# Performance work log

Measured on AMD Instinct MI355X. Metric: run time of the kernel, lower is better.

## Reference

```python
"""Two-layer interleaved hybrid decoder trunk (causal).

Layer i uses token mixer (i mod 2): layer 0 = chunked gated DeltaNet, layer 1 = chunked
causal gMLP spatial gating. Each layer is wrapped in a macaron pair of half-step SwiGLU FFNs, and
every sub-layer uses sandwich RMSNorm:
    x = x + 0.5 * post1(FFN1(pre1(x)))
    x = x +       post2(MIX (pre2(x)))
    x = x + 0.5 * post3(FFN2(pre3(x)))
Input  x: (BATCH, SEQ, D_MODEL) float32.  Output: (BATCH, SEQ, D_MODEL).
"""
import math
import jax, jax.numpy as jnp
from jax import lax

D_MODEL = 1024
BATCH = 4
SEQ = 8192
DEPTH = 2

N_MIXERS = 2
D_FF = 2816
RMS_EPS = 1e-6
LN_EPS = 1e-5
DN_HEAD_DIM = 128
DN_HEADS = D_MODEL // DN_HEAD_DIM
DN_WIDTH = DN_HEADS * DN_HEAD_DIM
DN_CONV = 4
DN_CHUNK = 64
SG_WIDTH = 2 * D_MODEL
SG_GROUPS = 8
SG_CHUNK = 128
N_A = (DEPTH + 1) // 2
N_B = DEPTH // 2


def rmsnorm(x, g, eps=RMS_EPS):
    xf = x.astype(jnp.float32)
    y = xf * lax.rsqrt(jnp.mean(xf * xf, axis=-1, keepdims=True) + eps)
    return (y * g.astype(jnp.float32)).astype(x.dtype)


def layernorm(x, g, b, eps=LN_EPS):
    xf = x.astype(jnp.float32)
    mu = jnp.mean(xf, axis=-1, keepdims=True)
    xc = xf - mu
    y = xc * lax.rsqrt(jnp.mean(xc * xc, axis=-1, keepdims=True) + eps)
    return (y * g.astype(jnp.float32) + b.astype(jnp.float32)).astype(x.dtype)


def l2norm(x, eps=1e-6):
    return x * lax.rsqrt(jnp.sum(x * x, axis=-1, keepdims=True) + eps)


def swiglu(h, w_gate, w_up, w_down):
    return (jax.nn.silu(h @ w_gate) * (h @ w_up)) @ w_down


def causal_short_conv(x, w):
    K = w.shape[0]
    S = x.shape[1]
    xp = jnp.pad(x, ((0, 0), (K - 1, 0), (0, 0)))
    return sum(xp[:, j:j + S, :] * w[j] for j in range(K))


def gated_delta_rule(q, k, v, g, beta):
    '''Chunked gated delta rule.
    S_t = exp(g_t) S_{t-1} (I - beta_t k_t k_t^T) + beta_t k_t v_t^T (state [d_k, d_v]),
    o_t = S_t^T q_t.  q,k: [B,H,S,Dk]; v: [B,H,S,Dv]; g, beta: [B,H,S]; all float32.'''
    B, H, S, Dk = q.shape
    Dv = v.shape[-1]
    C = DN_CHUNK
    N = S // C
    q = q * (Dk ** -0.5)
    q = q.reshape(B, H, N, C, Dk)
    k = k.reshape(B, H, N, C, Dk)
    v = v.reshape(B, H, N, C, Dv)
    g = g.reshape(B, H, N, C)
    beta = beta.reshape(B, H, N, C)
    gc = jnp.cumsum(g, axis=-1)
    causal = jnp.tril(jnp.ones((C, C), dtype=bool))
    strict = jnp.tril(jnp.ones((C, C), dtype=bool), -1)
    diff = gc[..., :, None] - gc[..., None, :]
    decay = jnp.where(causal, jnp.exp(jnp.where(causal, diff, 0.0)), 0.0)
    k_beta = k * beta[..., None]
    v_beta = v * beta[..., None]
    L = jnp.where(strict, jnp.einsum('bhnid,bhnjd->bhnij', k_beta, k) * decay, 0.0)
    A = L + jnp.eye(C, dtype=jnp.float32)
    rhs = jnp.concatenate([v_beta, k_beta * jnp.exp(gc)[..., None]], axis=-1)
    sol = lax.linalg.triangular_solve(A, rhs, left_side=True, lower=True, unit_diagonal=True)
    u = sol[..., :Dv]
    w = sol[..., Dv:]
    attn = jnp.where(causal, jnp.einsum('bhnid,bhnjd->bhnij', q, k) * decay, 0.0)
    q_dec = q * jnp.exp(gc)[..., None]
    k_dec = k * jnp.exp(gc[..., -1:] - gc)[..., None]
    g_last = jnp.exp(gc[..., -1])

    def step(state, xs):
        u_i, w_i, attn_i, qd_i, kd_i, gl_i = xs
        v_new = u_i - jnp.einsum('bhck,bhkv->bhcv', w_i, state)
        o = jnp.einsum('bhck,bhkv->bhcv', qd_i, state) + jnp.einsum('bhij,bhjv->bhiv', attn_i, v_new)
        state = state * gl_i[..., None, None] + jnp.einsum('bhck,bhcv->bhkv', kd_i, v_new)
        return state, o

    xs = tuple(jnp.moveaxis(t, 2, 0) for t in (u, w, attn, q_dec, k_dec, g_last))
    s0 = jnp.zeros((B, H, Dk, Dv), jnp.float32)
    _, o = lax.scan(step, s0, xs)
    return jnp.moveaxis(o, 0, 2).reshape(B, H, S, Dv)


def gated_deltanet(h, w_in, conv_w, a_log, dt_bias, norm_g, w_out):
    B, S, _ = h.shape
    H, Dh, W = DN_HEADS, DN_HEAD_DIM, DN_WIDTH
    f32 = jnp.float32
    proj = h @ w_in
    qkv = proj[..., :3 * W]
    z = proj[..., 3 * W:4 * W]
    b_raw = proj[..., 4 * W:4 * W + H]
    a_raw = proj[..., 4 * W + H:]
    qkv = jax.nn.silu(causal_short_conv(qkv, conv_w))
    q, k, v = jnp.split(qkv, 3, axis=-1)
    to_heads = lambda t: t.reshape(B, S, H, Dh).transpose(0, 2, 1, 3).astype(f32)
    q = l2norm(to_heads(q))
    k = l2norm(to_heads(k))
    v = to_heads(v)
    beta = jax.nn.sigmoid(b_raw.astype(f32)).transpose(0, 2, 1)
    g = (-jnp.exp(a_log.astype(f32)) *
         jax.nn.softplus(a_raw.astype(f32) + dt_bias.astype(f32))).transpose(0, 2, 1)
    o = gated_delta_rule(q, k, v, g, beta).transpose(0, 2, 1, 3)
    o = rmsnorm(o, norm_g) * jax.nn.silu(z.reshape(B, S, H, Dh).astype(f32))
    return o.reshape(B, S, W).astype(h.dtype) @ w_out


def spatial_gating(h, w_in, b_in, ln_g, ln_b, w_s, b_s, w_out):
    B, S, _ = h.shape
    E, G, C = SG_WIDTH, SG_GROUPS, SG_CHUNK
    N = S // C
    zz = jax.nn.gelu(h @ w_in + b_in, approximate=False)
    u = zz[..., :E]
    v = layernorm(zz[..., E:], ln_g, ln_b)
    mask = jnp.tril(jnp.ones((C, C), dtype=bool))
    w_c = jnp.where(mask, w_s, 0.0)
    vg = v.reshape(B, N, C, G, E // G)
    mixed = jnp.einsum('gts,bnsgc->bntgc', w_c, vg) + b_s.T[None, None, :, :, None]
    return (u * mixed.reshape(B, S, E)) @ w_out


def setup_inputs(seed: int = 0) -> dict:
    key = jax.random.key(seed)
    ks = jax.random.split(key, 20)
    D, F, H, Dh, W = D_MODEL, D_FF, DN_HEADS, DN_HEAD_DIM, DN_WIDTH
    E, G, C = SG_WIDTH, SG_GROUPS, SG_CHUNK
    nrm = jax.random.normal
    x = nrm(ks[0], (BATCH, SEQ, D), jnp.float32)
    norm_g = 1.0 + 0.02 * nrm(ks[1], (DEPTH, 6, D), jnp.float32)
    ffn_w_gate = nrm(ks[2], (DEPTH, 2, D, F), jnp.float32) * D ** -0.5
    ffn_w_up = nrm(ks[3], (DEPTH, 2, D, F), jnp.float32) * D ** -0.5
    ffn_w_down = nrm(ks[4], (DEPTH, 2, F, D), jnp.float32) * F ** -0.5
    dn_w_in = nrm(ks[5], (N_A, D, 4 * W + 2 * H), jnp.float32) * D ** -0.5
    dn_conv_w = nrm(ks[6], (N_A, DN_CONV, 3 * W), jnp.float32) * DN_CONV ** -0.5
    dn_a_log = jnp.log(jax.random.uniform(ks[7], (N_A, H), jnp.float32, minval=1.0, maxval=16.0))
    dt = jnp.exp(jax.random.uniform(ks[8], (N_A, H), jnp.float32,
                                    minval=math.log(1e-3), maxval=math.log(1e-1)))
    dn_dt_bias = dt + jnp.log(-jnp.expm1(-dt))
    dn_norm_g = 1.0 + 0.02 * nrm(ks[9], (N_A, Dh), jnp.float32)
    dn_w_out = nrm(ks[10], (N_A, W, D), jnp.float32) * W ** -0.5
    sg_w_in = nrm(ks[11], (N_B, D, 2 * E), jnp.float32) * D ** -0.5
    sg_b_in = 0.02 * nrm(ks[12], (N_B, 2 * E), jnp.float32)
    sg_ln_g = 1.0 + 0.02 * nrm(ks[13], (N_B, E), jnp.float32)
    sg_ln_b = 0.02 * nrm(ks[14], (N_B, E), jnp.float32)
    sg_w_s = nrm(ks[15], (N_B, G, C, C), jnp.float32) * C ** -0.5
    sg_b_s = 1.0 + 0.02 * nrm(ks[16], (N_B, G, C), jnp.float32)
    sg_w_out = nrm(ks[17], (N_B, E, D), jnp.float32) * E ** -0.5
    return {'x': x, 'norm_g': norm_g, 'ffn_w_gate': ffn_w_gate, 'ffn_w_up': ffn_w_up,
            'ffn_w_down': ffn_w_down, 'dn_w_in': dn_w_in, 'dn_conv_w': dn_conv_w,
            'dn_a_log': dn_a_log, 'dn_dt_bias': dn_dt_bias, 'dn_norm_g': dn_norm_g,
            'dn_w_out': dn_w_out, 'sg_w_in': sg_w_in, 'sg_b_in': sg_b_in, 'sg_ln_g': sg_ln_g,
            'sg_ln_b': sg_ln_b, 'sg_w_s': sg_w_s, 'sg_b_s': sg_b_s, 'sg_w_out': sg_w_out}


def reference(x, norm_g, ffn_w_gate, ffn_w_up, ffn_w_down, dn_w_in, dn_conv_w, dn_a_log,
              dn_dt_bias, dn_norm_g, dn_w_out, sg_w_in, sg_b_in, sg_ln_g, sg_ln_b, sg_w_s,
              sg_b_s, sg_w_out):
    for i in range(DEPTH):
        ng = norm_g[i]
        h = rmsnorm(x, ng[0])
        x = x + 0.5 * rmsnorm(swiglu(h, ffn_w_gate[i, 0], ffn_w_up[i, 0], ffn_w_down[i, 0]), ng[1])
        h = rmsnorm(x, ng[2])
        j = i // N_MIXERS
        if i % N_MIXERS == 0:
            m = gated_deltanet(h, dn_w_in[j], dn_conv_w[j], dn_a_log[j], dn_dt_bias[j],
                               dn_norm_g[j], dn_w_out[j])
        else:
            m = spatial_gating(h, sg_w_in[j], sg_b_in[j], sg_ln_g[j], sg_ln_b[j], sg_w_s[j],
                               sg_b_s[j], sg_w_out[j])
        x = x + rmsnorm(m, ng[3])
        h = rmsnorm(x, ng[4])
        x = x + 0.5 * rmsnorm(swiglu(h, ffn_w_gate[i, 1], ffn_w_up[i, 1], ffn_w_down[i, 1]), ng[5])
    return x
```

## Files before the change

kernel.hip:

```cpp
#include <hip/hip_runtime.h>
#include <hip/hip_cooperative_groups.h>
#include <cstdio>
namespace cg = cooperative_groups;

#ifndef MK_ONE_LAUNCH
#define MK_ONE_LAUNCH 1
#endif

#define LAS __attribute__((address_space(3)))
typedef unsigned short bf16_t;
typedef short bf16x8 __attribute__((ext_vector_type(8)));
typedef float f32x4 __attribute__((ext_vector_type(4)));
typedef float f32x2 __attribute__((ext_vector_type(2)));
typedef unsigned u32x4 __attribute__((ext_vector_type(4)));
typedef unsigned u32x2 __attribute__((ext_vector_type(2)));

constexpr int T = 32768, DM = 1024, FF = 2816, SEQ = 8192;
constexpr int NTHR = 512;
constexpr size_t MiB = 1048576;
constexpr size_t SZ_WGU = (size_t)5632 * 1024 * 2, SZ_WD = (size_t)1024 * 2816 * 2;
constexpr size_t OFF_WGU = 0;
constexpr size_t OFF_WD = OFF_WGU + 4 * SZ_WGU;
constexpr size_t OFF_WDNIN = OFF_WD + 4 * SZ_WD;
constexpr size_t OFF_WDNOUT = OFF_WDNIN + (size_t)4352 * 1024 * 2;
// ... 193 lines not shown
                *(u32x4*)(O + (size_t)(row0 + ai * 128 + m * 16) * FF + col0) = w;
            }
    }
};
struct EpiDnIn {
    bf16_t* QKV; bf16_t* Z; float* BA; bf16_t* HALO;
    __device__ __forceinline__ void operator()(const f32x4 (&acc)[2][2][4][2], const pg8::Unit& u, int wr, int wc, int fr, int fq) const {
        const int row0 = u.pm * 256 + wr * 64 + fr;
#pragma unroll
        for (int ai = 0; ai < 2; ++ai)
#pragma unroll
            for (int m = 0; m < 4; ++m) {
                const int r = row0 + ai * 128 + m * 16;
#pragma unroll
                for (int bj = 0; bj < 2; ++bj) {
                    const int c0 = u.pn * 256 + bj * 128 + wc * 32 + 8 * fq;
                    const f32x4 v0 = acc[ai][bj][m][0], v1 = acc[ai][bj][m][1];
                    if (u.pn < 16) {
                        u32x4 w; w.x = cvt_pk_bf16(v0[0], v0[1]); w.y = cvt_pk_bf16(v0[2], v0[3]); w.z = cvt_pk_bf16(v1[0], v1[1]); w.w = cvt_pk_bf16(v1[2], v1[3]);
                        if (u.pn < 12) {
                            *(u32x4*)(QKV + (size_t)r * 3072 + c0) = w;
                            const int rl = r & 63;
                            if (rl >= 61) *(u32x4*)(HALO + ((size_t)(r >> 6) * 3 + (rl - 61)) * 3072 + c0) = w;
                        } else *(u32x4*)(Z + (size_t)r * 1024 + (c0 - 3072)) = w;
                    } else if (c0 < 4112) { *(f32x4*)(BA + (size_t)r * 16 + (c0 - 4096)) = v0; *(f32x4*)(BA + (size_t)r * 16 + (c0 - 4096) + 4) = v1; }
                }
            }
    }
};
struct EpiSgIn {
    bf16_t* U; bf16_t* V; const float* bias;
    __device__ __forceinline__ void operator()(const f32x4 (&acc)[2][2][4][2], const pg8::Unit& u, int wr, int wc, int fr, int fq) const {
        const int row0 = u.pm * 256 + wr * 64 + fr;
        bf16_t* base = u.pn < 8 ? U : V;
        const int cb = (u.pn < 8 ? u.pn : u.pn - 8) * 256;
        f32x4 bv[2][2];
#pragma unroll
        for (int bj = 0; bj < 2; ++bj)
#pragma unroll
            for (int n = 0; n < 2; ++n) bv[bj][n] = *(const f32x4*)(bias + u.pn * 256 + bj * 128 + wc * 32 + 8 * fq + 4 * n);
#pragma unroll
        for (int ai = 0; ai < 2; ++ai)
#pragma unroll
            for (int m = 0; m < 4; ++m) {
                const int r = row0 + ai * 128 + m * 16;
#pragma unroll
                for (int bj = 0; bj < 2; ++bj) {
                    const int c0 = cb + bj * 128 + wc * 32 + 8 * fq;
                    const f32x4 v0 = acc[ai][bj][m][0] + bv[bj][0], v1 = acc[ai][bj][m][1] + bv[bj][1];
                    u32x4 w; w.x = cvt_pk_bf16(gelu_f(v0[0]), gelu_f(v0[1])); w.y = cvt_pk_bf16(gelu_f(v0[2]), gelu_f(v0[3]));
                    w.z = cvt_pk_bf16(gelu_f(v1[0]), gelu_f(v1[1])); w.w = cvt_pk_bf16(gelu_f(v1[2]), gelu_f(v1[3]));
                    *(u32x4*)(base + (size_t)r * 2048 + c0) = w;
                }
            }
    }
};

template <class Epi>
__device__ __forceinline__ void run_gemm(LAS unsigned char* lds, const bf16_t* A, int lda, const bf16_t* Bt, int M, int N, int K, const Epi& E) {
    pg8::Gemm g; g.A = A; g.Bt = Bt; g.M = M; g.N = N; g.K = K; g.lda = lda;
    pg8::StaticOrder S; S.init(M, N, (int)ogdim(), obid());
    pg8::gemm_phase<Epi>(lds, g, S, E);
}

__device__ __forceinline__ void prep_weights(const Params& p, LAS unsigned char* lds) {
    LAS float* tile = (LAS float*)lds;
    const int tid = otid();
    const int total = 4 * 704 + 4 * 352 + 544 + 128 + 512 + 256;
    for (int unit = obid(); unit < total; unit += ogdim()) {
        int uu = unit, K, ldn, ncols; const float* src; bf16_t* dst; bool perm; int g2, kt;
        if (uu < 2816) { const int i = uu / 704; uu -= i * 704; K = 1024; g2 = uu >> 3; kt = uu & 7;
            const int g = 2 * g2, pn = g >> 3, bj = (g >> 2) & 1, wc = g & 3;
            src = (bj ? p.w_up : p.w_gate) + (size_t)i * 1024 * 2816 + (128 * pn + 32 * wc); ldn = 2816; ncols = 64; perm = true;
            dst = (bf16_t*)(p.ws + OFF_WGU + i * SZ_WGU);
        } else if ((uu -= 2816) < 1408) { const int i = uu / 352; uu -= i * 352; K = 2816; g2 = uu / 22; kt = uu % 22;
            src = p.w_down + (size_t)i * 2816 * 1024 + 64 * g2; ldn = 1024; ncols = 64; perm = true; dst = (bf16_t*)(p.ws + OFF_WD + i * SZ_WD);
        } else if ((uu -= 1408) < 544) { K = 1024; g2 = uu >> 3; kt = uu & 7; src = p.dn_w_in + 64 * g2; ldn = 4112; ncols = 4112 - 64 * g2; perm = true; dst = (bf16_t*)(p.ws + OFF_WDNIN);
        } else if ((uu -= 544) < 128) { K = 1024; g2 = uu >> 3; kt = uu & 7; src = p.dn_w_out + 64 * g2; ldn = 1024; ncols = 64; perm = true; dst = (bf16_t*)(p.ws + OFF_WDNOUT);
        } else if ((uu -= 128) < 512) { K = 1024; g2 = uu >> 3; kt = uu & 7; src = p.sg_w_in + 64 * g2; ldn = 4096; ncols = 64; perm = true; dst = (bf16_t*)(p.ws + OFF_WSGIN);
        } else { uu -= 512; K = 2048; g2 = uu >> 4; kt = uu & 15; src = p.sg_w_out + 64 * g2; ldn = 1024; ncols = 64; perm = true; dst = (bf16_t*)(p.ws + OFF_WSGOUT); }
        const int c4 = (tid & 15) * 4, k0 = tid >> 4, kb = kt * 128;
#pragma unroll
        for (int it = 0; it < 4; ++it) { const int k = k0 + 32 * it;
            f32x4 v = (f32x4){0.f, 0.f, 0.f, 0.f};
            if (c4 < ncols) v = *(const f32x4*)(src + (size_t)(kb + k) * ldn + c4);
            tile[k * 65 + c4] = v[0]; tile[k * 65 + c4 + 1] = v[1]; tile[k * 65 + c4 + 2] = v[2]; tile[k * 65 + c4 + 3] = v[3]; }
        __syncthreads();
#pragma unroll
        for (int it = 0; it < 2; ++it) {
            const int rho = (tid >> 4) + 32 * it, kseg = tid & 15, sc = (rho & 32) + (perm ? perm32(rho & 31) : (rho & 31));
            float v[8];
#pragma unroll
            for (int i = 0; i < 8; ++i) v[i] = tile[(kseg * 8 + i) * 65 + sc];
            u32x4 w; w.x = cvt_pk_bf16(v[0], v[1]); w.y = cvt_pk_bf16(v[2], v[3]); w.z = cvt_pk_bf16(v[4], v[5]); w.w = cvt_pk_bf16(v[6], v[7]);
            *(u32x4*)(dst + (size_t)(g2 * 64 + rho) * K + kb + kseg * 8) = w;
        }
        __syncthreads();
    }
    bf16_t* Ws = (bf16_t*)(p.ws + OFF_WS);
    for (int i = obid() * NTHR + tid; i < 8 * 128 * 128 / 2; i += ogdim() * NTHR) {
        const int e = i * 2, s = e & 127, t = (e >> 7) & 127;
        const f32x2 v = *(const f32x2*)(p.sg_w_s + e);
        ((unsigned*)Ws)[i] = cvt_pk_bf16(s <= t ? v.x : 0.f, (s + 1) <= t ? v.y : 0.f);
    }
}

__device__ __forceinline__ void phase_rowwise(const float* xin, float* xout, const bf16_t* y, const float* g_post, float coef, const float* g_pre, bf16_t* h) {
    const int tid_ = otid(), wid = tid_ >> 6, lane = tid_ & 63;
    for (int row0 = (obid() * 8 + wid) * 2; row0 < T; row0 += ogdim() * 16) {
        f32x4 xv[2][4]; u32x2 yv[2][4];
#pragma unroll
        for (int r = 0; r < 2; ++r)
#pragma unroll
            for (int i = 0; i < 4; ++i) { xv[r][i] = *(const f32x4*)(xin + (size_t)(row0 + r) * DM + i * 256 + lane * 4);
                if (y) yv[r][i] = *(const u32x2*)(y + (size_t)(row0 + r) * DM + i * 256 + lane * 4); }
        if (y) {
            float ss[2] = {0.f, 0.f}; f32x4 yf[2][4];
#pragma unroll
            for (int r = 0; r < 2; ++r)
#pragma unroll
                for (int i = 0; i < 4; ++i) { yf[r][i] = (f32x4){bf_lo(yv[r][i].x), bf_hi(yv[r][i].x), bf_lo(yv[r][i].y), bf_hi(yv[r][i].y)};
                    ss[r] += yf[r][i][0] * yf[r][i][0] + yf[r][i][1] * yf[r][i][1] + yf[r][i][2] * yf[r][i][2] + yf[r][i][3] * yf[r][i][3]; }
#pragma unroll
            for (int o = 32; o >= 1; o >>= 1) { ss[0] += __shfl_xor(ss[0], o); ss[1] += __shfl_xor(ss[1], o); }
#pragma unroll
            for (int r = 0; r < 2; ++r) { const float rs = rsqrtf(ss[r] * (1.0f / DM) + 1e-6f) * coef;
#pragma unroll
                for (int i = 0; i < 4; ++i) { const f32x4 gp = *(const f32x4*)(g_post + i * 256 + lane * 4); xv[r][i] += yf[r][i] * gp * rs; } }
        }
#pragma unroll
        for (int r = 0; r < 2; ++r)
#pragma unroll
            for (int i = 0; i < 4; ++i) *(f32x4*)(xout + (size_t)(row0 + r) * DM + i * 256 + lane * 4) = xv[r][i];
        if (g_pre) {
            float ss[2] = {0.f, 0.f};
#pragma unroll
            for (int r = 0; r < 2; ++r)
#pragma unroll
                for (int i = 0; i < 4; ++i) ss[r] += xv[r][i][0] * xv[r][i][0] + xv[r][i][1] * xv[r][i][1] + xv[r][i][2] * xv[r][i][2] + xv[r][i][3] * xv[r][i][3];
#pragma unroll
            for (int o = 32; o >= 1; o >>= 1) { ss[0] += __shfl_xor(ss[0], o); ss[1] += __shfl_xor(ss[1], o); }
#pragma unroll
            for (int r = 0; r < 2; ++r) { const float rs = rsqrtf(ss[r] * (1.0f / DM) + 1e-6f);
#pragma unroll
                for (int i = 0; i < 4; ++i) { const f32x4 gp = *(const f32x4*)(g_pre + i * 256 + lane * 4); const f32x4 hv = xv[r][i] * gp * rs;
                    u32x2 w; w.x = cvt_pk_bf16(hv[0], hv[1]); w.y = cvt_pk_bf16(hv[2], hv[3]);
                    *(u32x2*)(h + (size_t)(row0 + r) * DM + i * 256 + lane * 4) = w; } }
        }
    }
}

constexpr int QS_LD = 136, XT_LD = 72;
constexpr int L_LM = 0, L_SC = L_LM + 64 * 64 * 4, L_QS = L_SC + 5 * 64 * 4, L_KS = L_QS + 64 * QS_LD * 2, L_VS = L_KS + 64 * QS_LD * 2, L_AT = L_VS + 64 * QS_LD * 2,
              L_XT = L_AT + 64 * XT_LD * 2, L_KD = L_XT + 256 * XT_LD * 2, L_D1END = L_KD + 128 * XT_LD * 2;
static_assert(L_D1END <= 160 * 1024, "LDS");

__device__ __forceinline__ bf16x8 lds_frag(LAS unsigned char* base, int ld_elems, int r0, int k0, int fr, int fq) {
    return *(const LAS bf16x8*)(base + ((r0 + fr) * ld_elems + k0 + 8 * fq) * 2);
}

#define RELAUNDER() const int tid = otid(), wid = tid >> 6, lane = tid & 63, fr = lane & 15, fq = lane >> 4; (void)wid; (void)lane; (void)fr; (void)fq
__device__ __forceinline__ void phase_dn_local(const Params& p, int half, LAS unsigned char* lds, bool dry) {
    bf16_t* QKV = (bf16_t*)(p.ws + OFF_QKV); const bf16_t* HALO = (const bf16_t*)(p.ws + OFF_HALO); const float* BA = (const float*)(p.ws + OFF_BA);
    bf16_t* Pg = (bf16_t*)(p.ws + OFF_P); bf16_t* Ng = (bf16_t*)(p.ws + OFF_N); float* GL = (float*)(p.ws + OFF_GL);
    LAS float* sc_gc = (LAS float*)(lds + L_SC); LAS float* sc_beta = sc_gc + 64; LAS float* sc_egc = sc_gc + 128; LAS float* sc_ekd = sc_gc + 192;
    LAS float* Lm = (LAS float*)(lds + L_LM);
    for (int item = obid(); item < 2048; item += ogdim()) {
        const int n = item & 127, h = (item >> 7) & 7, bl = item >> 10, b = half * 2 + bl;
        const int t0 = b * SEQ + n * 64;
        __syncthreads();
        {
            RELAUNDER();
            const int row = tid >> 3, seg = tid & 7;
#pragma unroll 1
            for (int part = 0; part < 3; ++part) {
                const int cb = part * 1024 + h * 128 + seg * 16;
                float a[16];
#pragma unroll
                for (int c = 0; c < 16; ++c) a[c] = 0.f;
#pragma unroll
                for (int j = 0; j < 4; ++j) {
                    const int rr = row - 3 + j;
                    const bf16_t* src = nullptr;
                    if (rr >= 0) src = QKV + (size_t)(t0 + rr) * 3072 + cb;
                    else if (n > 0) src = HALO + ((size_t)((t0 >> 6) - 1) * 3 + (rr + 3)) * 3072 + cb;
                    if (src) {
                        const u32x4 x0 = *(const u32x4*)src, x1 = *(const u32x4*)(src + 8);
                        const float* wj = p.dn_conv_w + j * 3072 + cb;
                        const f32x4 w0 = *(const f32x4*)wj, w1 = *(const f32x4*)(wj + 4), w2 = *(const f32x4*)(wj + 8), w3 = *(const f32x4*)(wj + 12);
                        a[0] += w0[0] * bf_lo(x0.x); a[1] += w0[1] * bf_hi(x0.x); a[2] += w0[2] * bf_lo(x0.y); a[3] += w0[3] * bf_hi(x0.y);
                        a[4] += w1[0] * bf_lo(x0.z); a[5] += w1[1] * bf_hi(x0.z); a[6] += w1[2] * bf_lo(x0.w); a[7] += w1[3] * bf_hi(x0.w);
                        a[8] += w2[0] * bf_lo(x1.x); a[9] += w2[1] * bf_hi(x1.x); a[10] += w2[2] * bf_lo(x1.y); a[11] += w2[3] * bf_hi(x1.y);
                        a[12] += w3[0] * bf_lo(x1.z); a[13] += w3[1] * bf_hi(x1.z); a[14] += w3[2] * bf_lo(x1.w); a[15] += w3[3] * bf_hi(x1.w);
                    }
                }
                float ss = 0.f;
#pragma unroll
                for (int c = 0; c < 16; ++c) { a[c] = silu_f(a[c]); ss += a[c] * a[c]; }
                float scl = 1.0f;
                if (part < 2) {
                    ss += __shfl_xor(ss, 1); ss += __shfl_xor(ss, 2); ss += __shfl_xor(ss, 4);
                    scl = rsqrtf(ss + 1e-6f) * (part == 0 ? 0.08838834764831845f : 1.0f);
                }
                u32x4 o0, o1;
                o0.x = cvt_pk_bf16(a[0] * scl, a[1] * scl); o0.y = cvt_pk_bf16(a[2] * scl, a[3] * scl); o0.z = cvt_pk_bf16(a[4] * scl, a[5] * scl); o0.w = cvt_pk_bf16(a[6] * scl, a[7] * scl);
                o1.x = cvt_pk_bf16(a[8] * scl, a[9] * scl); o1.y = cvt_pk_bf16(a[10] * scl, a[11] * scl); o1.z = cvt_pk_bf16(a[12] * scl, a[13] * scl); o1.w = cvt_pk_bf16(a[14] * scl, a[15] * scl);
                LAS unsigned char* dstp = lds + (part == 0 ? L_QS : part == 1 ? L_KS : L_VS) + (row * QS_LD + seg * 16) * 2;
                *(LAS u32x4*)dstp = o0; *(LAS u32x4*)(dstp + 16) = o1;
            }
        }
        if (otid() < 64) {
            const int lane = otid() & 63;
            const float braw = BA[(size_t)(t0 + lane) * 16 + h], araw = BA[(size_t)(t0 + lane) * 16 + 8 + h];
            const float beta = 1.0f / (1.0f + __expf(-braw));
            const float xx = araw + p.dn_dt_bias[h];
            const float sp = fmaxf(xx, 0.f) + log1pf(__expf(-fabsf(xx)));
            float g = -__expf(p.dn_a_log[h]) * sp;
#pragma unroll
            for (int o = 1; o < 64; o <<= 1) { const float t = __shfl_up(g, o); if (lane >= o) g += t; }
            const float glast = __shfl(g, 63);
            sc_gc[lane] = g; sc_beta[lane] = beta; sc_egc[lane] = __expf(g); sc_ekd[lane] = __expf(glast - g);
            if (lane == 0) GL[(b * 8 + h) * 128 + n] = __expf(glast);
        }
        __syncthreads();
        {
            RELAUNDER();
            const int kind = wid >> 2, fi = wid & 3;
            const int i = 16 * fi + fr; const float gci = sc_gc[i], bi = sc_beta[i];
            bf16x8 yf[4];
#pragma unroll
            for (int ks = 0; ks < 4; ++ks) yf[ks] = lds_frag(lds + (kind ? L_QS : L_KS), QS_LD, 16 * fi, 32 * ks, fr, fq);
            for (int fj = 0; fj < 4; ++fj) {
                f32x4 acc = (f32x4){0.f, 0.f, 0.f, 0.f};
                if (fj <= fi) {
#pragma unroll
                    for (int ks = 0; ks < 4; ++ks) acc = MF(lds_frag(lds + L_KS, QS_LD, 16 * fj, 32 * ks, fr, fq), yf[ks], acc);
                }
                const int j0 = 16 * fj + 4 * fq;
                float v[4];
#pragma unroll
                for (int r = 0; r < 4; ++r) { const int j = j0 + r; const bool keep = kind ? (j <= i) : (j < i);
                    v[r] = keep ? acc[r] * __expf(gci - sc_gc[j]) * (kind ? 1.0f : bi) : 0.f; }
                if (kind == 0) *(LAS f32x4*)(Lm + i * 64 + j0) = (f32x4){v[0], v[1], v[2], v[3]};
                else { u32x2 w; w.x = cvt_pk_bf16(v[0], v[1]); w.y = cvt_pk_bf16(v[2], v[3]); *(LAS u32x2*)(lds + L_AT + (i * XT_LD + j0) * 2) = w; }
            }
            const int dk = tid & 127, cq = tid >> 7;
            float kv[16];
#pragma unroll
            for (int c = 0; c < 16; ++c) kv[c] = bf2f(*(const LAS bf16_t*)(lds + L_KS + ((16 * cq + c) * QS_LD + dk) * 2)) * sc_ekd[16 * cq + c];
            u32x4 o0, o1;
            o0.x = cvt_pk_bf16(kv[0], kv[1]); o0.y = cvt_pk_bf16(kv[2], kv[3]); o0.z = cvt_pk_bf16(kv[4], kv[5]); o0.w = cvt_pk_bf16(kv[6], kv[7]);
            o1.x = cvt_pk_bf16(kv[8], kv[9]); o1.y = cvt_pk_bf16(kv[10], kv[11]); o1.z = cvt_pk_bf16(kv[12], kv[13]); o1.w = cvt_pk_bf16(kv[14], kv[15]);
            LAS unsigned char* dstp = lds + L_KD + (dk * XT_LD + 16 * cq) * 2;
            *(LAS u32x4*)dstp = o0; *(LAS u32x4*)(dstp + 16) = o1;
        }
        __syncthreads();
        if (otid() < 256) {
            RELAUNDER();
            float x[64];
            const bool isw = tid >= 128; const int cc = tid & 127;
            LAS unsigned char* srcm = lds + (isw ? L_KS : L_VS);
#pragma unroll
            for (int i = 0; i < 64; ++i) x[i] = bf2f(*(const LAS bf16_t*)(srcm + (i * QS_LD + cc) * 2)) * sc_beta[i] * (isw ? sc_egc[i] : 1.0f);
#pragma unroll
            for (int i = 1; i < 64; ++i) {
                float s = x[i];
#pragma unroll
                for (int j4 = 0; j4 < (i + 3) / 4; ++j4) {
                    const f32x4 l = *(const LAS f32x4*)(Lm + i * 64 + 4 * j4);
                    s -= l[0] * x[4 * j4]; s -= l[1] * x[4 * j4 + 1]; s -= l[2] * x[4 * j4 + 2]; s -= l[3] * x[4 * j4 + 3];
                }
                x[i] = s;
                __builtin_amdgcn_sched_barrier(0);
            }
            LAS unsigned char* dstp = lds + L_XT + tid * XT_LD * 2;
#pragma unroll
            for (int q = 0; q < 8; ++q) { u32x4 w; w.x = cvt_pk_bf16(x[8 * q], x[8 * q + 1]); w.y = cvt_pk_bf16(x[8 * q + 2], x[8 * q + 3]); w.z = cvt_pk_bf16(x[8 * q + 4], x[8 * q + 5]); w.w = cvt_pk_bf16(x[8 * q + 6], x[8 * q + 7]);
                *(LAS u32x4*)(dstp + q * 16) = w; }
        }
        __syncthreads();
        {
            RELAUNDER();
            LAS unsigned char* uT = lds + L_XT; LAS unsigned char* wT = lds + L_XT + 128 * XT_LD * 2;
            const int fi = wid & 3, cf0 = (wid >> 2) * 4, i = 16 * fi + fr;
            bf16x8 af[2];
#pragma unroll
            for (int ks = 0; ks < 2; ++ks) af[ks] = lds_frag(lds + L_AT, XT_LD, 16 * fi, 32 * ks, fr, fq);
            const float egi = sc_egc[i];
#pragma unroll
            for (int cf = 0; cf < 4; ++cf) {
                const int c0 = 16 * (cf0 + cf);
                f32x4 aw = (f32x4){0.f, 0.f, 0.f, 0.f}, au = aw;
#pragma unroll
                for (int ks = 0; ks < 2; ++ks) { aw = MF(lds_frag(wT, XT_LD, c0, 32 * ks, fr, fq), af[ks], aw); au = MF(lds_frag(uT, XT_LD, c0, 32 * ks, fr, fq), af[ks], au); }
                const u32x2 qv = *(const LAS u32x2*)(lds + L_QS + (i * QS_LD + c0 + 4 * fq) * 2);
                u32x2 wr_, wo;
                wr_.x = cvt_pk_bf16(bf_lo(qv.x) * egi - aw[0], bf_hi(qv.x) * egi - aw[1]); wr_.y = cvt_pk_bf16(bf_lo(qv.y) * egi - aw[2], bf_hi(qv.y) * egi - aw[3]);
                wo.x = cvt_pk_bf16(au[0], au[1]); wo.y = cvt_pk_bf16(au[2], au[3]);
                bf16_t* rowp = QKV + (size_t)(t0 + i) * 3072 + h * 128 + c0 + 4 * fq;
                if (!dry) { *(u32x2*)rowp = wr_; *(u32x2*)(rowp + 1024) = wo; }
            }
            bf16_t* Pn = Pg + (size_t)((bl * 8 + h) * 128 + n) * 16384; bf16_t* Nn = Ng + (size_t)((bl * 8 + h) * 128 + n) * 16384;
            bf16x8 kf[2], uf[2];
#pragma unroll
            for (int ks = 0; ks < 2; ++ks) { kf[ks] = lds_frag(lds + L_KD, XT_LD, 16 * wid, 32 * ks, fr, fq); uf[ks] = lds_frag(uT, XT_LD, 16 * wid, 32 * ks, fr, fq); }
#pragma unroll
            for (int cf = 0; cf < 8; ++cf) {
                f32x4 ap = (f32x4){0.f, 0.f, 0.f, 0.f}, an = ap;
#pragma unroll
                for (int ks = 0; ks < 2; ++ks) { ap = MF(lds_frag(wT, XT_LD, 16 * cf, 32 * ks, fr, fq), kf[ks], ap); an = MF(lds_frag(lds + L_KD, XT_LD, 16 * cf, 32 * ks, fr, fq), uf[ks], an); }
                u32x2 w1, w2; w1.x = cvt_pk_bf16(ap[0], ap[1]); w1.y = cvt_pk_bf16(ap[2], ap[3]); w2.x = cvt_pk_bf16(an[0], an[1]); w2.y = cvt_pk_bf16(an[2], an[3]);
                *(u32x2*)(Pn + (16 * wid + fr) * 128 + 16 * cf + 4 * fq) = w1;
                *(u32x2*)(Nn + (16 * wid + fr) * 128 + 16 * cf + 4 * fq) = w2;
            }
        }
    }
}

__device__ __forceinline__ void phase_dn_scan(const Params& p, int half, LAS unsigned char* lds, bool dry) {
    const int tid = otid(), wid = tid >> 6, lane = tid & 63, fr = lane & 15, fq = lane >> 4;
    const bf16_t* Pg = (const bf16_t*)(p.ws + OFF_P); bf16_t* Ng = (bf16_t*)(p.ws + OFF_N); const float* GL = (const float*)(p.ws + OFF_GL);
    constexpr int ST_LD = 136;
    for (int item = obid(); item < 128; item += ogdim()) {
        const int slice = item & 7, bh = item >> 3, bl = bh >> 3, h = bh & 7, b = half * 2 + bl;
        const bf16_t* Pb = Pg + (size_t)((bl * 8 + h) * 128) * 16384 + (16 * wid + fr) * 128 + 8 * fq;
        bf16_t* Nb = Ng + (size_t)((bl * 8 + h) * 128) * 16384 + (slice * 16 + fr) * 128 + 16 * wid + 4 * fq;
        const float* glb = GL + (b * 8 + h) * 128;
        __syncthreads();
        float s[4] = {0.f, 0.f, 0.f, 0.f};
        *(LAS u32x2*)(lds + (fr * ST_LD + 16 * wid + 4 * fq) * 2) = (u32x2){0u, 0u};
        bf16x8 pf[4][4]; u32x2 nf[4]; float glf[4];
#define SC_LOAD(slot, nn) do { _Pragma("unroll") for (int ks = 0; ks < 4; ++ks) pf[slot][ks] = *(const bf16x8*)(Pb + (size_t)(nn) * 16384 + 32 * ks); \
        nf[slot] = *(const u32x2*)(Nb + (size_t)(nn) * 16384); glf[slot] = glb[nn]; } while (0)
        SC_LOAD(0, 0); SC_LOAD(1, 1); SC_LOAD(2, 2); SC_LOAD(3, 3);
        for (int n4 = 0; n4 < 128; n4 += 4) {
#pragma unroll
            for (int u = 0; u < 4; ++u) {
                const int n = n4 + u;
                asm volatile("s_waitcnt lgkmcnt(0)" ::: "memory"); __builtin_amdgcn_s_barrier(); asm volatile("" ::: "memory");
                LAS unsigned char* stc = lds + (n & 1) * (16 * ST_LD * 2); LAS unsigned char* stn = lds + ((n + 1) & 1) * (16 * ST_LD * 2);
                f32x4 acc0 = (f32x4){0.f, 0.f, 0.f, 0.f}, acc1 = acc0;
                acc0 = MF(pf[u][0], *(const LAS bf16x8*)(stc + (fr * ST_LD + 8 * fq) * 2), acc0);
                acc1 = MF(pf[u][1], *(const LAS bf16x8*)(stc + (fr * ST_LD + 32 + 8 * fq) * 2), acc1);
                acc0 = MF(pf[u][2], *(const LAS bf16x8*)(stc + (fr * ST_LD + 64 + 8 * fq) * 2), acc0);
                acc1 = MF(pf[u][3], *(const LAS bf16x8*)(stc + (fr * ST_LD + 96 + 8 * fq) * 2), acc1);
                const float gl = glf[u];
                s[0] = gl * s[0] + bf_lo(nf[u].x) - (acc0[0] + acc1[0]); s[1] = gl * s[1] + bf_hi(nf[u].x) - (acc0[1] + acc1[1]);
                s[2] = gl * s[2] + bf_lo(nf[u].y) - (acc0[2] + acc1[2]); s[3] = gl * s[3] + bf_hi(nf[u].y) - (acc0[3] + acc1[3]);
                u32x2 w; w.x = cvt_pk_bf16(s[0], s[1]); w.y = cvt_pk_bf16(s[2], s[3]);
                *(LAS u32x2*)(stn + (fr * ST_LD + 16 * wid + 4 * fq) * 2) = w;
                if (!dry) *(u32x2*)(Nb + (size_t)n * 16384) = w;
                if (n + 4 < 128) SC_LOAD(u, n + 4);
            }
        }
#undef SC_LOAD
    }
}

__device__ __forceinline__ void phase_dn_out(const Params& p, int half, bool dry) {
    const int tid = otid(), wid = tid >> 6, lane = tid & 63, fr = lane & 15, fq = lane >> 4;
#ifdef DBG_PSRC
    bf16_t* QKV = (bf16_t*)(p.ws + OFF_QKV); const bf16_t* Ng = (const bf16_t*)(p.ws + OFF_P); const bf16_t* Z = (const bf16_t*)(p.ws + OFF_Z);
#else
    bf16_t* QKV = (bf16_t*)(p.ws + OFF_QKV); const bf16_t* Ng = (const bf16_t*)(p.ws + OFF_N); const bf16_t* Z = (const bf16_t*)(p.ws + OFF_Z);
#endif
    for (int it = obid(); it < 1024; it += ogdim()) {
        const int item = it * 2 + (wid >> 2), fi = wid & 3;
        const int n = item & 127, h = (item >> 7) & 7, bl = item >> 10, b = half * 2 + bl;
        const int t = b * SEQ + n * 64 + 16 * fi + fr;
        f32x4 acc[8];
#pragma unroll
        for (int f = 0; f < 8; ++f) acc[f] = (f32x4){0.f, 0.f, 0.f, 0.f};
        if (n > 0) {
            const bf16_t* St = Ng + (size_t)((bl * 8 + h) * 128 + n - 1) * 16384 + fr * 128 + 8 * fq;
            const bf16_t* Rp = QKV + (size_t)t * 3072 + h * 128 + 8 * fq;
#pragma unroll
            for (int ks = 0; ks < 4; ++ks) {
                const bf16x8 rf = *(const bf16x8*)(Rp + 32 * ks);
#pragma unroll
                #ifdef DBG_RONLY
                for (int f = 0; f < 8; ++f) acc[f] = MF(rf, rf, acc[f]);
#else
                for (int f = 0; f < 8; ++f) acc[f] = MF(*(const bf16x8*)(St + f * 16 * 128 + 32 * ks), rf, acc[f]);
#endif
            }
        }
        bf16_t* op = QKV + (size_t)t * 3072 + 1024 + h * 128 + 4 * fq;
        float ss = 0.f;
#pragma unroll
        for (int f = 0; f < 8; ++f) { const u32x2 o1 = *(const u32x2*)(op + 16 * f);
            acc[f][0] += bf_lo(o1.x); acc[f][1] += bf_hi(o1.x); acc[f][2] += bf_lo(o1.y); acc[f][3] += bf_hi(o1.y);
            ss += acc[f][0] * acc[f][0] + acc[f][1] * acc[f][1] + acc[f][2] * acc[f][2] + acc[f][3] * acc[f][3]; }
        ss += __shfl_xor(ss, 16); ss += __shfl_xor(ss, 32);
        const float rs = rsqrtf(ss * (1.0f / 128.0f) + 1e-6f);
        const bf16_t* zp = Z + (size_t)t * 1024 + h * 128 + 4 * fq;
#pragma unroll
        for (int f = 0; f < 8; ++f) {
            const u32x2 zv = *(const u32x2*)(zp + 16 * f); const f32x4 gn = *(const f32x4*)(p.dn_norm_g + 16 * f + 4 * fq);
            u32x2 w; w.x = cvt_pk_bf16(acc[f][0] * rs * gn[0] * silu_f(bf_lo(zv.x)), acc[f][1] * rs * gn[1] * silu_f(bf_hi(zv.x)));
            w.y = cvt_pk_bf16(acc[f][2] * rs * gn[2] * silu_f(bf_lo(zv.y)), acc[f][3] * rs * gn[3] * silu_f(bf_hi(zv.y)));
            if (!dry) *(u32x2*)(op + 16 * f) = w;
        }
    }
}

__device__ __forceinline__ void phase_sg_stats(const Params& p) {
    const int tid_ = otid(), wid = tid_ >> 6, lane = tid_ & 63;
    const bf16_t* V = (const bf16_t*)(p.ws + OFF_V); float* ST = (float*)(p.ws + OFF_STATS);
    for (int row = obid() * 8 + wid; row < T; row += ogdim() * 8) {
        float v[32]; float sum = 0.f;
#pragma unroll
        for (int i = 0; i < 4; ++i) { const u32x4 x = *(const u32x4*)(V + (size_t)row * 2048 + i * 512 + lane * 8);
            v[8 * i] = bf_lo(x.x); v[8 * i + 1] = bf_hi(x.x); v[8 * i + 2] = bf_lo(x.y); v[8 * i + 3] = bf_hi(x.y); v[8 * i + 4] = bf_lo(x.z); v[8 * i + 5] = bf_hi(x.z); v[8 * i + 6] = bf_lo(x.w); v[8 * i + 7] = bf_hi(x.w); }
#pragma unroll
        for (int i = 0; i < 32; ++i) sum += v[i];
#pragma unroll
        for (int o = 32; o >= 1; o >>= 1) sum += __shfl_xor(sum, o);
        const float mean = sum * (1.0f / 2048.0f); float q = 0.f;
#pragma unroll
        for (int i = 0; i < 32; ++i) { const float d = v[i] - mean; q += d * d; }
#pragma unroll
        for (int o = 32; o >= 1; o >>= 1) q += __shfl_xor(q, o);
        if (lane == 0) *(f32x2*)(ST + (size_t)row * 2) = (f32x2){mean, rsqrtf(q * (1.0f / 2048.0f) + 1e-5f)};
    }
}

constexpr int VT_LD = 136;
__device__ __forceinline__ void phase_sg_mix(const Params& p, LAS unsigned char* lds, bool dry) {
    const int tid = otid(), wid = tid >> 6, lane = tid & 63, fr = lane & 15, fq = lane >> 4;
    const bf16_t* V = (const bf16_t*)(p.ws + OFF_V); bf16_t* U = (bf16_t*)(p.ws + OFF_U); const float* ST = (const float*)(p.ws + OFF_STATS);
    const bf16_t* Ws = (const bf16_t*)(p.ws + OFF_WS);
    LAS float* lst = (LAS float*)(lds + 256 * VT_LD * 2);
    for (int item = obid(); item < 2048; item += ogdim()) {
        const int g = item & 7, cn = item >> 3, t0 = cn * 128;
        __syncthreads();
        if (tid < 256) lst[tid] = ST[(size_t)t0 * 2 + tid];
        __syncthreads();
        {
            const int c = tid & 255, sh = tid >> 8;
            const float lg = p.sg_ln_g[g * 256 + c], lb = p.sg_ln_b[g * 256 + c];
#pragma unroll 2
            for (int sg = 0; sg < 8; ++sg) {
                const int s0 = 64 * sh + 8 * sg; float v[8];
#pragma unroll
                for (int i = 0; i < 8; ++i) v[i] = (bf2f(V[(size_t)(t0 + s0 + i) * 2048 + g * 256 + c]) - lst[2 * (s0 + i)]) * lst[2 * (s0 + i) + 1] * lg + lb;
                u32x4 w; w.x = cvt_pk_bf16(v[0], v[1]); w.y = cvt_pk_bf16(v[2], v[3]); w.z = cvt_pk_bf16(v[4], v[5]); w.w = cvt_pk_bf16(v[6], v[7]);
                *(LAS u32x4*)(lds + (c * VT_LD + s0) * 2) = w;
            }
        }
        __syncthreads();
        f32x4 acc[8][2];
#pragma unroll
        for (int tf = 0; tf < 8; ++tf) { acc[tf][0] = (f32x4){0.f, 0.f, 0.f, 0.f}; acc[tf][1] = acc[tf][0]; }
        const bf16_t* Wg = Ws + (size_t)g * 16384 + fr * 128 + 8 * fq;
#pragma unroll
        for (int ks = 0; ks < 4; ++ks) {
            const bf16x8 v0 = lds_frag(lds, VT_LD, 32 * wid, 32 * ks, fr, fq), v1 = lds_frag(lds, VT_LD, 32 * wid + 16, 32 * ks, fr, fq);
#pragma unroll
            for (int tf = 0; tf < 8; ++tf) {
                if (32 * ks <= 16 * tf + 15) {
                    const bf16x8 wf = *(const bf16x8*)(Wg + tf * 16 * 128 + 32 * ks);
                    acc[tf][0] = MF(v0, wf, acc[tf][0]); acc[tf][1] = MF(v1, wf, acc[tf][1]);
                }
            }
        }
#pragma unroll
        for (int tf = 0; tf < 8; ++tf) {
            const int t = 16 * tf + fr; const float bs = p.sg_b_s[g * 128 + t];
#pragma unroll
            for (int cf = 0; cf < 2; ++cf) {
                bf16_t* up = U + (size_t)(t0 + t) * 2048 + g * 256 + 32 * wid + 16 * cf + 4 * fq;
                const u32x2 uv = *(const u32x2*)up;
                u32x2 w; w.x = cvt_pk_bf16(bf_lo(uv.x) * (acc[tf][cf][0] + bs), bf_hi(uv.x) * (acc[tf][cf][1] + bs));
                w.y = cvt_pk_bf16(bf_lo(uv.y) * (acc[tf][cf][2] + bs), bf_hi(uv.y) * (acc[tf][cf][3] + bs));
                if (!dry) *(u32x2*)up = w;
            }
        }
    }
}

constexpr int NPH = 27;
__device__ __forceinline__ bool probe_rep(int ph) {
#if PROBE_REP == 1
    return ph == 1 || ph == 2 || ph == 4 || ph == 11 || ph == 13 || ph == 14 || ph == 16 || ph == 17 || ph == 19 || ph == 22 || ph == 24 || ph == 25;
#elif PROBE_REP == 2
    return ph == 0 || ph == 3 || ph == 12 || ph == 15 || ph == 18 || ph == 23 || ph == 26 || ph == 20;
#elif PROBE_REP == 3
    return ph == 5 || ph == 8 || ph == 7 || ph == 10 || ph == 21;
#elif PROBE_REP == 4
    return ph == 6 || ph == 9;
#else
    return false;
#endif
}
__device__ __forceinline__ void run_phase(const Params& p, int ph_, LAS unsigned char* lds) {
    const int ph = ph_ & 0xff; const float rcoef = (ph_ & 0x100) ? 0.0f : 1.0f;
    unsigned char* ws = p.ws;
    bf16_t* H = (bf16_t*)(ws + OFF_H); bf16_t* Y = (bf16_t*)(ws + OFF_Y); bf16_t* ACT = (bf16_t*)(ws + OFF_ACT);
    const float* ng = p.norm_g;
    int ffn = -1, sub = 0;
    if (ph >= 1 && ph <= 3) { ffn = 0; sub = ph - 1; }
    else if (ph >= 13 && ph <= 15) { ffn = 1; sub = ph - 13; }
    else if (ph >= 16 && ph <= 18) { ffn = 2; sub = ph - 16; }
    else if (ph >= 24 && ph <= 26) { ffn = 3; sub = ph - 24; }
    if (ffn >= 0) {
        if (sub == 0) { EpiSwiGLU e; e.O = ACT; run_gemm(lds, H, DM, (const bf16_t*)(ws + OFF_WGU + ffn * SZ_WGU), T, 2 * FF, DM, e); }
        else if (sub == 1) { EpiBf16Y e; e.O = Y; run_gemm(lds, ACT, FF, (const bf16_t*)(ws + OFF_WD + ffn * SZ_WD), T, DM, FF, e); }
        else {
            const int layer = ffn >> 1, second = ffn & 1;
            const float* gpost = ng + (layer * 6 + (second ? 5 : 1)) * DM;
            const float* gpre = second ? (layer == 0 ? ng + (1 * 6 + 0) * DM : nullptr) : ng + (layer * 6 + 2) * DM;
            phase_rowwise(p.out, p.out, Y, gpost, 0.5f * rcoef, gpre, H);
        }
        return;
    }
    switch (ph) {
    case 0: prep_weights(p, lds); phase_rowwise(p.x, p.out, nullptr, nullptr, 0.f, ng, H); break;
    case 4: { EpiDnIn e; e.QKV = (bf16_t*)(ws + OFF_QKV); e.Z = (bf16_t*)(ws + OFF_Z); e.BA = (float*)(ws + OFF_BA); e.HALO = (bf16_t*)(ws + OFF_HALO);
        run_gemm(lds, H, DM, (const bf16_t*)(ws + OFF_WDNIN), T, 4352, DM, e); } break;
    case 5: case 8: phase_dn_local(p, ph == 8 ? 1 : 0, lds, rcoef == 0.0f); break;
    case 6: case 9: phase_dn_scan(p, ph == 9 ? 1 : 0, lds, rcoef == 0.0f); break;
    case 7: case 10: phase_dn_out(p, ph == 10 ? 1 : 0, rcoef == 0.0f); break;
    case 11: { EpiBf16Y e; e.O = Y; run_gemm(lds, (const bf16_t*)(ws + OFF_QKV) + 1024, 3072, (const bf16_t*)(ws + OFF_WDNOUT), T, DM, DM, e); } break;
    case 12: phase_rowwise(p.out, p.out, Y, ng + 3 * DM, rcoef, ng + 4 * DM, H); break;
    case 19: { EpiSgIn e; e.U = (bf16_t*)(ws + OFF_U); e.V = (bf16_t*)(ws + OFF_V); e.bias = p.sg_b_in;
        run_gemm(lds, H, DM, (const bf16_t*)(ws + OFF_WSGIN), T, 4096, DM, e); } break;
    case 20: phase_sg_stats(p); break;
    case 21: phase_sg_mix(p, lds, rcoef == 0.0f); break;
    case 22: { EpiBf16Y e; e.O = Y; run_gemm(lds, (const bf16_t*)(ws + OFF_U), 2048, (const bf16_t*)(ws + OFF_WSGOUT), T, DM, 2048, e); } break;
    case 23: phase_rowwise(p.out, p.out, Y, ng + (6 + 3) * DM, rcoef, ng + (6 + 4) * DM, H); break;
    default: break;
    }
}

constexpr int LDS_BYTES = 140 * 1024;
static_assert(L_D1END <= LDS_BYTES && pg8::STAGE_BYTES <= LDS_BYTES && 256 * VT_LD * 2 + 1024 <= LDS_BYTES, "LDS budget");

__global__ __launch_bounds__(512, 2) void mega(Params p, int ph_lo, int ph_hi) {
    extern __shared__ __attribute__((aligned(16))) unsigned char shm[];
    LAS unsigned char* lds = (LAS unsigned char*)shm;
#ifdef TEST_PH
    run_phase(p, TEST_PH, lds);
#else
    for (int ph = ph_lo; ph < ph_hi; ++ph) {
        if (ph > ph_lo) cg::this_grid().sync();
#ifdef PROBE_REP
        if (probe_rep(ph)) {
            Params q0 = p;
            asm volatile("" : "+s"(q0.ws), "+s"(q0.out), "+s"(q0.norm_g), "+s"(q0.x));
            run_phase(q0, ph | 0x100, lds);
            cg::this_grid().sync();
        }
#endif
        Params q = p;
        asm volatile("" : "+s"(q.ws), "+s"(q.out), "+s"(q.norm_g), "+s"(q.x));
        asm volatile("" : "+s"(q.dn_conv_w), "+s"(q.dn_a_log), "+s"(q.dn_dt_bias), "+s"(q.dn_norm_g));
        asm volatile("" : "+s"(q.sg_b_in), "+s"(q.sg_ln_g), "+s"(q.sg_ln_b), "+s"(q.sg_b_s));
        run_phase(q, ph, lds);
    }
#endif
}

extern "C" void kernel_launch(void* const* d_in, const int* in_sizes, int n_in, void* d_out, int out_size, void* d_ws, size_t ws_size, hipStream_t stream) {
    static int grid = 0;
    if (grid == 0) {
        if (n_in != 18 || in_sizes[0] != T * DM || out_size != T * DM || ws_size < WS_END) { fprintf(stderr, "kernel_launch: unexpected shapes (n_in %d, ws %zu, need %zu)\n", n_in, ws_size, (size_t)WS_END); grid = -1; return; }
        if (hipFuncSetAttribute((const void*)mega, hipFuncAttributeMaxDynamicSharedMemorySize, LDS_BYTES) != hipSuccess) { fprintf(stderr, "kernel_launch: hipFuncSetAttribute failed\n"); grid = -1; return; }
        int dev = 0, cus = 0, per_cu = 0;
        hipGetDevice(&dev); hipDeviceGetAttribute(&cus, hipDeviceAttributeMultiprocessorCount, dev);
        hipOccupancyMaxActiveBlocksPerMultiprocessor(&per_cu, (const void*)mega, NTHR, LDS_BYTES);
        if (per_cu < 1) { fprintf(stderr, "kernel_launch: occupancy query says 0 blocks per CU\n"); grid = -1; return; }
        grid = cus;
    }
    if (grid < 0) return;
    Params p{};
    p.x = (const float*)d_in[0]; p.norm_g = (const float*)d_in[1]; p.w_gate = (const float*)d_in[2]; p.w_up = (const float*)d_in[3]; p.w_down = (const float*)d_in[4];
    p.dn_w_in = (const float*)d_in[5]; p.dn_conv_w = (const float*)d_in[6]; p.dn_a_log = (const float*)d_in[7]; p.dn_dt_bias = (const float*)d_in[8]; p.dn_norm_g = (const float*)d_in[9];
    p.dn_w_out = (const float*)d_in[10]; p.sg_w_in = (const float*)d_in[11]; p.sg_b_in = (const float*)d_in[12]; p.sg_ln_g = (const float*)d_in[13]; p.sg_ln_b = (const float*)d_in[14];
    p.sg_w_s = (const float*)d_in[15]; p.sg_b_s = (const float*)d_in[16]; p.sg_w_out = (const float*)d_in[17];
    p.out = (float*)d_out; p.ws = (unsigned char*)d_ws;
#if MK_ONE_LAUNCH
    int lo = 0, hi = NPH;
    void* args[] = {&p, &lo, &hi};
    hipError_t e = hipLaunchCooperativeKernel((const void*)mega, dim3(grid), dim3(NTHR), args, LDS_BYTES, stream);
    if (e != hipSuccess) fprintf(stderr, "cooperative launch failed: %s (grid %d)\n", hipGetErrorString(e), grid);
#else
    for (int ph = 0; ph < NPH; ++ph) {
#ifdef SKIP_DN
        if (ph >= 4 && ph <= 12) continue;
#endif
#ifdef DBG_NOSCAN
        if (ph == 6 || ph == 9) continue;
        if (ph >= 8 && ph <= 10) continue;
#endif
#ifdef SKIP_SG
        if (ph >= 19 && ph <= 23) continue;
#endif
        hipLaunchKernelGGL(mega, dim3(grid), dim3(NTHR), LDS_BYTES, stream, p, ph, ph + 1);
    }
#endif
}
```

Before: 5.157 ms.

## Block the DeltaNet triangular solve with MFMA off-diagonal updates and XCD-aware scan mapping

The 64-step serial forward substitution in the chunk-local DeltaNet phase becomes four 16-row diagonal blocks. The off-diagonal contributions are computed with MFMA from a bf16 copy of the L matrix and staged through a new LDS scratch buffer. The beta/alpha loads are issued before the first barrier to hide global latency. The state scan remaps work items so each XCD handles adjacent heads, and it fetches per-chunk decay via readlane instead of per-step global loads. This costs more LDS (budget raised), extra barriers per chunk, and bf16 rounding of L in the off-diagonal products.

```diff
diff --git a/kernel.hip b/kernel.hip
--- a/kernel.hip
+++ b/kernel.hip
@@ -369,7 +369,7 @@
 
 constexpr int QS_LD = 136, XT_LD = 72;
 constexpr int L_LM = 0, L_SC = L_LM + 64 * 64 * 4, L_QS = L_SC + 5 * 64 * 4, L_KS = L_QS + 64 * QS_LD * 2, L_VS = L_KS + 64 * QS_LD * 2, L_AT = L_VS + 64 * QS_LD * 2,
-              L_XT = L_AT + 64 * XT_LD * 2, L_KD = L_XT + 256 * XT_LD * 2, L_D1END = L_KD + 128 * XT_LD * 2;
+              L_XT = L_AT + 64 * XT_LD * 2, L_KD = L_XT + 256 * XT_LD * 2, L_LB = L_KD + 128 * XT_LD * 2, L_SCR = L_LB + 64 * XT_LD * 2, L_D1END = L_SCR + 16 * 256 * 4;
 static_assert(L_D1END <= 160 * 1024, "LDS");
 
 __device__ __forceinline__ bf16x8 lds_frag(LAS unsigned char* base, int ld_elems, int r0, int k0, int fr, int fq) {
@@ -385,9 +385,16 @@
     for (int item = obid(); item < 2048; item += ogdim()) {
         const int n = item & 127, h = (item >> 7) & 7, bl = item >> 10, b = half * 2 + bl;
         const int t0 = b * SEQ + n * 64;
+        float braw = 0.f, araw = 0.f;
+        {
+            const int t = otid();
+            if (t < 64) { braw = BA[(size_t)(t0 + t) * 16 + h]; araw = BA[(size_t)(t0 + t) * 16 + 8 + h]; }
+        }
         __syncthreads();
         {
             RELAUNDER();
+            { LAS unsigned char* zp = lds + L_XT + (tid >> 1) * XT_LD * 2 + (tid & 1) * 64; const u32x4 z = (u32x4){0u, 0u, 0u, 0u};
+              *(LAS u32x4*)zp = z; *(LAS u32x4*)(zp + 16) = z; *(LAS u32x4*)(zp + 32) = z; *(LAS u32x4*)(zp + 48) = z; }
             const int row = tid >> 3, seg = tid & 7;
 #pragma unroll 1
             for (int part = 0; part < 3; ++part) {
@@ -428,7 +435,6 @@
         }
         if (otid() < 64) {
             const int lane = otid() & 63;
-            const float braw = BA[(size_t)(t0 + lane) * 16 + h], araw = BA[(size_t)(t0 + lane) * 16 + 8 + h];
             const float beta = 1.0f / (1.0f + __expf(-braw));
             const float xx = araw + p.dn_dt_bias[h];
             const float sp = fmaxf(xx, 0.f) + log1pf(__expf(-fabsf(xx)));
@@ -458,7 +464,8 @@
 #pragma unroll
                 for (int r = 0; r < 4; ++r) { const int j = j0 + r; const bool keep = kind ? (j <= i) : (j < i);
                     v[r] = keep ? acc[r] * __expf(gci - sc_gc[j]) * (kind ? 1.0f : bi) : 0.f; }
-                if (kind == 0) *(LAS f32x4*)(Lm + i * 64 + j0) = (f32x4){v[0], v[1], v[2], v[3]};
+                if (kind == 0) { *(LAS f32x4*)(Lm + i * 64 + j0) = (f32x4){v[0], v[1], v[2], v[3]};
+                    u32x2 w; w.x = cvt_pk_bf16(v[0], v[1]); w.y = cvt_pk_bf16(v[2], v[3]); *(LAS u32x2*)(lds + L_LB + (i * XT_LD + j0) * 2) = w; }
                 else { u32x2 w; w.x = cvt_pk_bf16(v[0], v[1]); w.y = cvt_pk_bf16(v[2], v[3]); *(LAS u32x2*)(lds + L_AT + (i * XT_LD + j0) * 2) = w; }
             }
             const int dk = tid & 127, cq = tid >> 7;
@@ -472,30 +479,51 @@
             *(LAS u32x4*)dstp = o0; *(LAS u32x4*)(dstp + 16) = o1;
         }
         __syncthreads();
-        if (otid() < 256) {
-            RELAUNDER();
-            float x[64];
-            const bool isw = tid >= 128; const int cc = tid & 127;
-            LAS unsigned char* srcm = lds + (isw ? L_KS : L_VS);
-#pragma unroll
-            for (int i = 0; i < 64; ++i) x[i] = bf2f(*(const LAS bf16_t*)(srcm + (i * QS_LD + cc) * 2)) * sc_beta[i] * (isw ? sc_egc[i] : 1.0f);
-#pragma unroll
-            for (int i = 1; i < 64; ++i) {
-                float s = x[i];
-#pragma unroll
-                for (int j4 = 0; j4 < (i + 3) / 4; ++j4) {
-                    const f32x4 l = *(const LAS f32x4*)(Lm + i * 64 + 4 * j4);
-                    s -= l[0] * x[4 * j4]; s -= l[1] * x[4 * j4 + 1]; s -= l[2] * x[4 * j4 + 2]; s -= l[3] * x[4 * j4 + 3];
+#pragma unroll
+        for (int I = 0; I < 4; ++I) {
+            if (I > 0) {
+                RELAUNDER();
+                LAS float* scr = (LAS float*)(lds + L_SCR);
+#pragma unroll
+                for (int cfi = 0; cfi < 2; ++cfi) {
+                    const int c0 = 32 * wid + 16 * cfi;
+                    f32x4 acc = (f32x4){0.f, 0.f, 0.f, 0.f};
+#pragma unroll
+                    for (int ks = 0; ks < (I == 3 ? 2 : 1); ++ks)
+                        acc = MF(lds_frag(lds + L_LB, XT_LD, 16 * I, 32 * ks, fr, fq), lds_frag(lds + L_XT, XT_LD, c0, 32 * ks, fr, fq), acc);
+#pragma unroll
+                    for (int r = 0; r < 4; ++r) scr[(4 * fq + r) * 256 + c0 + fr] = acc[r];
                 }
-                x[i] = s;
-                __builtin_amdgcn_sched_barrier(0);
-            }
-            LAS unsigned char* dstp = lds + L_XT + tid * XT_LD * 2;
-#pragma unroll
-            for (int q = 0; q < 8; ++q) { u32x4 w; w.x = cvt_pk_bf16(x[8 * q], x[8 * q + 1]); w.y = cvt_pk_bf16(x[8 * q + 2], x[8 * q + 3]); w.z = cvt_pk_bf16(x[8 * q + 4], x[8 * q + 5]); w.w = cvt_pk_bf16(x[8 * q + 6], x[8 * q + 7]);
-                *(LAS u32x4*)(dstp + q * 16) = w; }
-        }
-        __syncthreads();
+                __syncthreads();
+            }
+            if (otid() < 256) {
+                RELAUNDER();
+                float x[16];
+                const bool isw = tid >= 128; const int cc = tid & 127;
+                LAS unsigned char* srcm = lds + (isw ? L_KS : L_VS);
+                const LAS float* scr = (const LAS float*)(lds + L_SCR);
+#pragma unroll
+                for (int r = 0; r < 16; ++r) { const int i = 16 * I + r;
+                    x[r] = bf2f(*(const LAS bf16_t*)(srcm + (i * QS_LD + cc) * 2)) * sc_beta[i] * (isw ? sc_egc[i] : 1.0f);
+                    if (I > 0) x[r] -= scr[r * 256 + tid]; }
+#pragma unroll
+                for (int r = 1; r < 16; ++r) {
+                    float sacc = x[r];
+#pragma unroll
+                    for (int k4 = 0; k4 < (r + 3) / 4; ++k4) {
+                        const f32x4 l = *(const LAS f32x4*)(Lm + (16 * I + r) * 64 + 16 * I + 4 * k4);
+                        sacc -= l[0] * x[4 * k4]; sacc -= l[1] * x[4 * k4 + 1]; sacc -= l[2] * x[4 * k4 + 2]; sacc -= l[3] * x[4 * k4 + 3];
+                    }
+                    x[r] = sacc;
+                }
+                LAS unsigned char* dstp = lds + L_XT + (tid * XT_LD + 16 * I) * 2;
+                u32x4 w0, w1;
+                w0.x = cvt_pk_bf16(x[0], x[1]); w0.y = cvt_pk_bf16(x[2], x[3]); w0.z = cvt_pk_bf16(x[4], x[5]); w0.w = cvt_pk_bf16(x[6], x[7]);
+                w1.x = cvt_pk_bf16(x[8], x[9]); w1.y = cvt_pk_bf16(x[10], x[11]); w1.z = cvt_pk_bf16(x[12], x[13]); w1.w = cvt_pk_bf16(x[14], x[15]);
+                *(LAS u32x4*)dstp = w0; *(LAS u32x4*)(dstp + 16) = w1;
+            }
+            __syncthreads();
+        }
         {
             RELAUNDER();
             LAS unsigned char* uT = lds + L_XT; LAS unsigned char* wT = lds + L_XT + 128 * XT_LD * 2;
@@ -538,17 +566,20 @@
     const int tid = otid(), wid = tid >> 6, lane = tid & 63, fr = lane & 15, fq = lane >> 4;
     const bf16_t* Pg = (const bf16_t*)(p.ws + OFF_P); bf16_t* Ng = (bf16_t*)(p.ws + OFF_N); const float* GL = (const float*)(p.ws + OFF_GL);
     constexpr int ST_LD = 136;
-    for (int item = obid(); item < 128; item += ogdim()) {
-        const int slice = item & 7, bh = item >> 3, bl = bh >> 3, h = bh & 7, b = half * 2 + bl;
+    for (int blk = obid(); blk < 256; blk += ogdim()) {
+        const int xcd = blk & 7, j = blk >> 3;
+        if (j >= 16) continue;
+        const int slice = j & 7, bh = xcd * 2 + (j >> 3), bl = bh >> 3, h = bh & 7, b = half * 2 + bl;
         const bf16_t* Pb = Pg + (size_t)((bl * 8 + h) * 128) * 16384 + (16 * wid + fr) * 128 + 8 * fq;
         bf16_t* Nb = Ng + (size_t)((bl * 8 + h) * 128) * 16384 + (slice * 16 + fr) * 128 + 16 * wid + 4 * fq;
         const float* glb = GL + (b * 8 + h) * 128;
         __syncthreads();
         float s[4] = {0.f, 0.f, 0.f, 0.f};
         *(LAS u32x2*)(lds + (fr * ST_LD + 16 * wid + 4 * fq) * 2) = (u32x2){0u, 0u};
-        bf16x8 pf[4][4]; u32x2 nf[4]; float glf[4];
+        bf16x8 pf[4][4]; u32x2 nf[4];
+        const float gla = glb[lane], glb2 = glb[64 + lane];
 #define SC_LOAD(slot, nn) do { _Pragma("unroll") for (int ks = 0; ks < 4; ++ks) pf[slot][ks] = *(const bf16x8*)(Pb + (size_t)(nn) * 16384 + 32 * ks); \
-        nf[slot] = *(const u32x2*)(Nb + (size_t)(nn) * 16384); glf[slot] = glb[nn]; } while (0)
+        nf[slot] = *(const u32x2*)(Nb + (size_t)(nn) * 16384); } while (0)
         SC_LOAD(0, 0); SC_LOAD(1, 1); SC_LOAD(2, 2); SC_LOAD(3, 3);
         for (int n4 = 0; n4 < 128; n4 += 4) {
 #pragma unroll
@@ -561,7 +592,7 @@
                 acc1 = MF(pf[u][1], *(const LAS bf16x8*)(stc + (fr * ST_LD + 32 + 8 * fq) * 2), acc1);
                 acc0 = MF(pf[u][2], *(const LAS bf16x8*)(stc + (fr * ST_LD + 64 + 8 * fq) * 2), acc0);
                 acc1 = MF(pf[u][3], *(const LAS bf16x8*)(stc + (fr * ST_LD + 96 + 8 * fq) * 2), acc1);
-                const float gl = glf[u];
+                const float gl = __uint_as_float(__builtin_amdgcn_readlane(__float_as_uint(n4 < 64 ? gla : glb2), n & 63));
                 s[0] = gl * s[0] + bf_lo(nf[u].x) - (acc0[0] + acc1[0]); s[1] = gl * s[1] + bf_hi(nf[u].x) - (acc0[1] + acc1[1]);
                 s[2] = gl * s[2] + bf_lo(nf[u].y) - (acc0[2] + acc1[2]); s[3] = gl * s[3] + bf_hi(nf[u].y) - (acc0[3] + acc1[3]);
                 u32x2 w; w.x = cvt_pk_bf16(s[0], s[1]); w.y = cvt_pk_bf16(s[2], s[3]);
@@ -706,6 +737,14 @@
     return ph == 5 || ph == 8 || ph == 7 || ph == 10 || ph == 21;
 #elif PROBE_REP == 4
     return ph == 6 || ph == 9;
+#elif PROBE_REP == 5
+    return ph == 1 || ph == 13 || ph == 16 || ph == 24;
+#elif PROBE_REP == 7
+    return ph == 5 || ph == 8;
+#elif PROBE_REP == 8
+    return ph == 21;
+#elif PROBE_REP == 6
+    return ph == 2 || ph == 14 || ph == 17 || ph == 25;
 #else
     return false;
 #endif
@@ -750,7 +789,7 @@
     }
 }
 
-constexpr int LDS_BYTES = 140 * 1024;
+constexpr int LDS_BYTES = 157 * 1024;
 static_assert(L_D1END <= LDS_BYTES && pg8::STAGE_BYTES <= LDS_BYTES && 256 * VT_LD * 2 + 1024 <= LDS_BYTES, "LDS budget");
 
 __global__ __launch_bounds__(512, 2) void mega(Params p, int ph_lo, int ph_hi) {
```

Result: faster. 4.939 ms (-4.2%).
